# Optimization experiments

Measured on AMD Instinct MI355X. Metric: run time of the kernel, lower is better.

## Reference

```python
import jax, jax.numpy as jnp
from jax import lax
import numpy as np


D_MODEL = 2048
BATCH = 2
SEQ = 8192
DEPTH = 4

A_WIDTH = D_MODEL // 2
A_HEADS = 8
A_HEAD_DIM = A_WIDTH // A_HEADS
CONV_WIDTH = 4
LRU_C = 8.0
B_HEADS = 4
B_KEY_WIDTH = D_MODEL // 4
B_VAL_WIDTH = D_MODEL // 2
B_DK = B_KEY_WIDTH // B_HEADS
B_DV = B_VAL_WIDTH // B_HEADS
B_RANK = 16
GATE_NORMALIZER = 16.0
C_HEADS = 8
C_EXPAND = 128
C_KEY_WIDTH = C_HEADS * C_EXPAND
C_VAL_WIDTH = D_MODEL // 2
C_DV = C_VAL_WIDTH // C_HEADS
N_BRANCH = 3
CHUNK = 64
D_FF = 5632
EPS = 1e-6
EXP_CLIP = 80.0

IN_SPLITS = (A_WIDTH, A_WIDTH,
             B_KEY_WIDTH, B_KEY_WIDTH, B_VAL_WIDTH, B_VAL_WIDTH,
             B_RANK,
             C_KEY_WIDTH, C_KEY_WIDTH, C_VAL_WIDTH, C_VAL_WIDTH,
             N_BRANCH * D_MODEL)
IN_WIDTH = sum(IN_SPLITS)


def rms_norm(x, g):
    xf = x.astype(jnp.float32)
    y = xf * lax.rsqrt(jnp.mean(xf * xf, axis=-1, keepdims=True) + EPS)
    return (y * g.astype(jnp.float32)).astype(x.dtype)


def head_rms_norm(o, g):
    return o * lax.rsqrt(jnp.mean(o * o, axis=-1, keepdims=True) + EPS) * g.astype(jnp.float32)


def swiglu(h, w_gate, w_up, w_down):
    return (jax.nn.silu(h @ w_gate) * (h @ w_up)) @ w_down


def causal_depthwise_conv(x, w, b):
    s = x.shape[1]
    xp = jnp.pad(x, ((0, 0), (CONV_WIDTH - 1, 0), (0, 0)))
    out = b
    for k in range(CONV_WIDTH):
        out = out + xp[:, k:k + s] * w[k]
    return out


def rg_lru(x, w_a, b_a, w_x, b_x, lam):
    bsz, s, w = x.shape
    f32 = jnp.float32
    xf = x.astype(f32)
    xh = xf.reshape(bsz, s, A_HEADS, A_HEAD_DIM)
    r = jax.nn.sigmoid(jnp.einsum('bshi,hij->bshj', xh, w_a.astype(f32)).reshape(bsz, s, w) + b_a.astype(f32))
    i = jax.nn.sigmoid(jnp.einsum('bshi,hij->bshj', xh, w_x.astype(f32)).reshape(bsz, s, w) + b_x.astype(f32))
    log_a = -LRU_C * r * jax.nn.softplus(-lam.astype(f32))
    a = jnp.exp(log_a)
    u = jnp.sqrt(-jnp.expm1(2.0 * log_a)) * (i * xf)

    def combine(left, right):
        a1, b1 = left
        a2, b2 = right
        return a1 * a2, a2 * b1 + b2

    _, h = lax.associative_scan(combine, (a, u), axis=1)
    return h.astype(x.dtype)


def chunked_gated_linear_attention(q, k, v, log_f):
    bsz, s, h, dk = q.shape
    dv = v.shape[-1]
    n = s // CHUNK

    def to_chunks(t):
        return t.reshape(bsz, n, CHUNK, h, t.shape[-1]).transpose(1, 0, 3, 2, 4)

    causal = jnp.tril(jnp.ones((CHUNK, CHUNK), dtype=bool))[:, :, None]

    def step(state, inp):
        qc, kc, vc, gc = inp
        b = jnp.cumsum(gc, axis=2)
        diff = b[:, :, :, None, :] - b[:, :, None, :, :]
        decay = jnp.where(causal, jnp.exp(jnp.where(causal, diff, 0.0)), 0.0)
        scores = jnp.einsum('bhid,bhjd,bhijd->bhij', qc, kc, decay)
        o = (jnp.einsum('bhij,bhjv->bhiv', scores, vc)
             + jnp.einsum('bhid,bhdv->bhiv', qc * jnp.exp(b), state))
        b_last = b[:, :, -1:, :]
        state = (state * jnp.exp(b_last[:, :, 0, :, None])
                 + jnp.einsum('bhjd,bhjv->bhdv', kc * jnp.exp(b_last - b), vc))
        return state, o

    s0 = jnp.zeros((bsz, h, dk, dv), jnp.float32)
    _, o = lax.scan(step, s0, (to_chunks(q), to_chunks(k), to_chunks(v), to_chunks(log_f)))
    return o.transpose(1, 0, 3, 2, 4).reshape(bsz, s, h, dv)


def token_mixing(h, lb, w_in, conv_w, conv_b, lru_w_a, lru_b_a, lru_w_x, lru_b_x, lru_lambda,
                 gla_w2, gla_b2, gla_norm_g, hgrn_norm_g, w_br_a, w_br_b, w_br_c, w_out):
    bsz, s, _ = h.shape
    f32 = jnp.float32
    offsets = np.cumsum(IN_SPLITS)[:-1].tolist()
    (a_x, a_gate, b_q, b_k, b_v, b_g, b_lr,
     c_q, c_f, c_i, c_g, merge) = jnp.split(h @ w_in, offsets, axis=-1)

    a_conv = causal_depthwise_conv(a_x, conv_w, conv_b)
    y_a = jax.nn.gelu(a_gate) * rg_lru(a_conv, lru_w_a, lru_b_a, lru_w_x, lru_b_x, lru_lambda)

    q_b = b_q.astype(f32).reshape(bsz, s, B_HEADS, B_DK) * (B_DK ** -0.5)
    k_b = b_k.astype(f32).reshape(bsz, s, B_HEADS, B_DK)
    v_b = b_v.astype(f32).reshape(bsz, s, B_HEADS, B_DV)
    log_alpha = jax.nn.log_sigmoid((b_lr @ gla_w2 + gla_b2).astype(f32)) / GATE_NORMALIZER
    o_b = chunked_gated_linear_attention(q_b, k_b, v_b, log_alpha.reshape(bsz, s, B_HEADS, B_DK))
    y_b = (head_rms_norm(o_b, gla_norm_g).reshape(bsz, s, B_VAL_WIDTH)
           * jax.nn.silu(b_g.astype(f32))).astype(h.dtype)

    q_c = jax.nn.silu(c_q.astype(f32)).reshape(bsz, s, C_HEADS, C_EXPAND)
    f_logit = c_f.astype(f32)
    log_f = jax.nn.log_sigmoid(f_logit) + jnp.log1p(lb * jnp.exp(jnp.minimum(-f_logit, EXP_CLIP)))
    k_c = (1.0 - lb) * jax.nn.sigmoid(-f_logit)
    o_c = chunked_gated_linear_attention(
        q_c, k_c.reshape(bsz, s, C_HEADS, C_EXPAND),
        c_i.astype(f32).reshape(bsz, s, C_HEADS, C_DV), log_f.reshape(bsz, s, C_HEADS, C_EXPAND))
    y_c = (head_rms_norm(o_c, hgrn_norm_g).reshape(bsz, s, C_VAL_WIDTH)
           * jax.nn.sigmoid(c_g.astype(f32))).astype(h.dtype)

    g_a, g_b, g_c = jnp.split(jax.nn.sigmoid(merge), N_BRANCH, axis=-1)
    merged = g_a * (y_a @ w_br_a) + g_b * (y_b @ w_br_b) + g_c * (y_c @ w_br_c)
    return merged @ w_out


def setup_inputs(seed: int = 0) -> dict:
    key = jax.random.key(seed)
    ks = jax.random.split(key, 32)
    f32 = jnp.float32

    def w(k, shape, fan_in):
        return jax.random.normal(k, shape, f32) * (fan_in ** -0.5)

    def gain(k, shape):
        return 1.0 + 0.02 * jax.random.normal(k, shape, f32)

    def bias(k, shape):
        return 0.02 * jax.random.normal(k, shape, f32)

    L = DEPTH
    u = jax.random.uniform(ks[14], (L, A_WIDTH), f32, 0.9, 0.999)
    a0 = u ** (1.0 / LRU_C)
    lru_lambda = jnp.log(a0) - jnp.log1p(-a0)
    return {
        'x': jax.random.normal(ks[0], (BATCH, SEQ, D_MODEL), f32),
        'ffn1_pre_g': gain(ks[1], (L, D_MODEL)),
        'ffn1_w_gate': w(ks[2], (L, D_MODEL, D_FF), D_MODEL),
        'ffn1_w_up': w(ks[3], (L, D_MODEL, D_FF), D_MODEL),
        'ffn1_w_down': w(ks[4], (L, D_FF, D_MODEL), D_FF),
        'ffn1_post_g': gain(ks[5], (L, D_MODEL)),
        'mix_pre_g': gain(ks[6], (L, D_MODEL)),
        'w_in': w(ks[7], (L, D_MODEL, IN_WIDTH), D_MODEL),
        'conv_w': w(ks[8], (L, CONV_WIDTH, A_WIDTH), CONV_WIDTH),
        'conv_b': bias(ks[9], (L, A_WIDTH)),
        'lru_w_a': w(ks[10], (L, A_HEADS, A_HEAD_DIM, A_HEAD_DIM), A_HEAD_DIM),
        'lru_b_a': bias(ks[11], (L, A_WIDTH)),
        'lru_w_x': w(ks[12], (L, A_HEADS, A_HEAD_DIM, A_HEAD_DIM), A_HEAD_DIM),
        'lru_b_x': bias(ks[13], (L, A_WIDTH)),
        'lru_lambda': lru_lambda,
        'gla_w2': w(ks[15], (L, B_RANK, B_KEY_WIDTH), B_RANK),
        'gla_b2': bias(ks[16], (L, B_KEY_WIDTH)),
        'gla_norm_g': gain(ks[17], (L, B_DV)),
        'hgrn_lb_logits': jax.random.normal(ks[18], (L, C_KEY_WIDTH), f32),
        'hgrn_norm_g': gain(ks[19], (L, C_DV)),
        'w_br_a': w(ks[20], (L, A_WIDTH, D_MODEL), A_WIDTH),
        'w_br_b': w(ks[21], (L, B_VAL_WIDTH, D_MODEL), B_VAL_WIDTH),
        'w_br_c': w(ks[22], (L, C_VAL_WIDTH, D_MODEL), C_VAL_WIDTH),
        'w_out': w(ks[23], (L, D_MODEL, D_MODEL), D_MODEL),
        'mix_post_g': gain(ks[24], (L, D_MODEL)),
        'ffn2_pre_g': gain(ks[25], (L, D_MODEL)),
        'ffn2_w_gate': w(ks[26], (L, D_MODEL, D_FF), D_MODEL),
        'ffn2_w_up': w(ks[27], (L, D_MODEL, D_FF), D_MODEL),
        'ffn2_w_down': w(ks[28], (L, D_FF, D_MODEL), D_FF),
        'ffn2_post_g': gain(ks[29], (L, D_MODEL)),
    }


def reference(x, ffn1_pre_g, ffn1_w_gate, ffn1_w_up, ffn1_w_down, ffn1_post_g,
              mix_pre_g, w_in, conv_w, conv_b, lru_w_a, lru_b_a, lru_w_x, lru_b_x, lru_lambda,
              gla_w2, gla_b2, gla_norm_g, hgrn_lb_logits, hgrn_norm_g,
              w_br_a, w_br_b, w_br_c, w_out, mix_post_g,
              ffn2_pre_g, ffn2_w_gate, ffn2_w_up, ffn2_w_down, ffn2_post_g):
    lb_p = jax.nn.softmax(hgrn_lb_logits.astype(jnp.float32), axis=0)
    lb_all = jnp.cumsum(lb_p, axis=0) - lb_p[0:1]
    for l in range(DEPTH):
        x = x + 0.5 * rms_norm(swiglu(rms_norm(x, ffn1_pre_g[l]), ffn1_w_gate[l], ffn1_w_up[l],
                                      ffn1_w_down[l]), ffn1_post_g[l])
        mixed = token_mixing(rms_norm(x, mix_pre_g[l]), lb_all[l], w_in[l], conv_w[l], conv_b[l],
                             lru_w_a[l], lru_b_a[l], lru_w_x[l], lru_b_x[l], lru_lambda[l],
                             gla_w2[l], gla_b2[l], gla_norm_g[l], hgrn_norm_g[l],
                             w_br_a[l], w_br_b[l], w_br_c[l], w_out[l])
        x = x + rms_norm(mixed, mix_post_g[l])
        x = x + 0.5 * rms_norm(swiglu(rms_norm(x, ffn2_pre_g[l]), ffn2_w_gate[l], ffn2_w_up[l],
                                      ffn2_w_down[l]), ffn2_post_g[l])
    return x
```

## Files before the change

### kernel.hip

```cpp
#include <hip/hip_runtime.h>
#include <cstdio>
#include <cstdint>
#ifndef FP8_S0
#define FP8_S0 6
#endif
#ifndef FP8_F2_S0
#define FP8_F2_S0 7
#endif
#ifndef LRUA_G
#define LRUA_G 5
#endif
#ifndef LRUC_G
#define LRUC_G 6
#endif
#ifndef REP_M2
#define REP_M2 1
#endif
#ifndef REP_M4
#define REP_M4 1
#endif
#ifndef REP_M5
#define REP_M5 1
#endif
#ifndef REP_M6
// ... 143 lines not shown
        const int row0 = u.pm * BM + wr * 64 + fr, colt = wc * 32 + 8 * fq;
#pragma unroll
        for (int ai = 0; ai < 2; ++ai)
#pragma unroll
            for (int m = 0; m < 4; ++m) { const size_t row = (size_t)(row0 + ai * HALF + m * 16);
#pragma unroll
                for (int bj = 0; bj < 2; ++bj) { const f32x4 v0 = acc[ai][bj][m][0] * sc, v1 = acc[ai][bj][m][1] * sc; unsigned q[8];
#pragma unroll
                    for (int j = 0; j < 4; ++j) { const float s0 = 255.0f * __builtin_amdgcn_rcpf(1.0f + __builtin_amdgcn_exp2f(-1.44269504089f * __builtin_amdgcn_fmed3f(v0[j], -30.f, 30.f))) + 0.5f,
                                                              s1 = 255.0f * __builtin_amdgcn_rcpf(1.0f + __builtin_amdgcn_exp2f(-1.44269504089f * __builtin_amdgcn_fmed3f(v1[j], -30.f, 30.f))) + 0.5f;
                        q[j] = (unsigned)__builtin_amdgcn_fmed3f(s0, 1.0f, 255.0f); q[4 + j] = (unsigned)__builtin_amdgcn_fmed3f(s1, 1.0f, 255.0f); }
                    u32x2 w; w.x = q[0] | (q[1] << 8) | (q[2] << 16) | (q[3] << 24); w.y = q[4] | (q[5] << 8) | (q[6] << 16) | (q[7] << 24);
                    *(u32x2*)(Q + row * 6144 + u.pn * BM + colt + bj * HALF) = w; } }
    }
};
struct EpiGate8 {
    static constexpr bool PERM = true, AFTER_DRAIN = false, SEGMENTED = false;
    unsigned char* Q; const float* ba; const float* bx;
    __device__ __forceinline__ void operator()(const f32x4 (&acc)[2][2][4][2], const Unit& u, int wr, int wc, int fr, int fq) const {
        const int row0 = u.pm * BM + wr * 64 + fr, colt = wc * 32 + 8 * fq, ch = u.pn * HALF + colt;
        float b[2][8];
#pragma unroll
        for (int k = 0; k < 8; ++k) { b[0][k] = ba[ch + k]; b[1][k] = bx[ch + k]; }
#pragma unroll
        for (int ai = 0; ai < 2; ++ai)
#pragma unroll
            for (int m = 0; m < 4; ++m) { unsigned char* rowp = Q + (size_t)(row0 + ai * HALF + m * 16) * 2048 + u.pn * BM + colt;
#pragma unroll
                for (int bj = 0; bj < 2; ++bj) { const f32x4 v0 = acc[ai][bj][m][0], v1 = acc[ai][bj][m][1]; unsigned q[8];
#pragma unroll
// ... 24 lines not shown
struct EpiSwiGLU8 {
    static constexpr bool PERM = true, AFTER_DRAIN = false, SEGMENTED = false;
    bf16_t* O; int ldc; float sc; unsigned char* O8; float s8; PG8_LAS unsigned* mx;
    __device__ __forceinline__ void operator()(const f32x4 (&acc)[2][2][4][2], const Unit& u, int wr, int wc, int fr, int fq) const {
        const int row0 = u.pm * BM + wr * 64 + fr, col0 = u.pn * HALF + wc * 32 + 8 * fq;
        float lm = 0.f;
#pragma unroll
        for (int ai = 0; ai < 2; ++ai)
#pragma unroll
            for (int m = 0; m < 4; ++m) { const size_t ro = (size_t)(row0 + ai * HALF + m * 16) * ldc + col0;
                float r[8];
#pragma unroll
                for (int n = 0; n < 2; ++n)
#pragma unroll
                    for (int j = 0; j < 4; ++j) { const float g = acc[ai][0][m][n][j] * sc, up = acc[ai][1][m][n][j] * sc; r[n * 4 + j] = g * sigmoidf_fast(g) * up; }
                if (O8) {
#pragma unroll
                    for (int k = 0; k < 8; ++k) r[k] = __builtin_amdgcn_fmed3f(r[k] * s8, -448.0f, 448.0f);
                    u32x2 w; w.x = cvt_pk4_fp8(r[0], r[1], r[2], r[3]); w.y = cvt_pk4_fp8(r[4], r[5], r[6], r[7]); *(u32x2*)(O8 + ro) = w; }
                else {
#pragma unroll
                    for (int k = 0; k < 8; ++k) lm = fmaxf(lm, fabsf(r[k]));
                    u32x4 w; w.x = cvt_pk_bf16(r[0], r[1]); w.y = cvt_pk_bf16(r[2], r[3]); w.z = cvt_pk_bf16(r[4], r[5]); w.w = cvt_pk_bf16(r[6], r[7]);
                    *(u32x4*)(O + ro) = w; } }
        if (!O8 && mx) {
#pragma unroll
            for (int o = 1; o < 64; o <<= 1) lm = fmaxf(lm, __shfl_xor(lm, o));
            if ((fr | fq) == 0) __hip_atomic_fetch_max(mx, __float_as_uint(lm), __ATOMIC_RELAXED, __HIP_MEMORY_SCOPE_WORKGROUP);
            asm volatile("s_waitcnt lgkmcnt(0)" ::: "memory"); }
    }
};
struct EpiRaw8 {
    static constexpr bool PERM = true, AFTER_DRAIN = false, SEGMENTED = false;
    bf16_t* O; int ldc; float sc;
    __device__ __forceinline__ void operator()(const f32x4 (&acc)[2][2][4][2], const Unit& u, int wr, int wc, int fr, int fq) const {
        const int row0 = u.pm * BM + wr * 64 + fr, col0 = u.pn * BM + wc * 32 + 8 * fq;
#pragma unroll
        for (int ai = 0; ai < 2; ++ai)
#pragma unroll
            for (int m = 0; m < 4; ++m) { bf16_t* rowp = O + (size_t)(row0 + ai * HALF + m * 16) * ldc + col0;
// ... 180 lines not shown
#ifndef H_PITCH
#define H_PITCH 2048
#endif
constexpr int HP = H_PITCH;
constexpr float EPS = 1e-6f;
constexpr size_t MiB = 1u << 20;
constexpr size_t WS_CTL = 0, CTL_ZERO_BYTES = 1 * MiB;
constexpr size_t WS_LB = 1 * MiB;
constexpr size_t WS_CA = 2 * MiB, WS_CH = 3 * MiB, WS_HIN = 4 * MiB, WS_LDT = 5 * MiB;
constexpr size_t WS_W = 8 * MiB, WL_STRIDE = 217 * MiB;
constexpr size_t WL_GU1 = 0, WL_D1 = 44 * MiB, WL_IN = 66 * MiB, WL_GT = 127 * MiB, WL_BR = 131 * MiB, WL_OUT = 143 * MiB, WL_GU2 = 151 * MiB, WL_D2 = 195 * MiB;
constexpr size_t WS_MGQ = (1068 + 288) * MiB;
constexpr size_t WS_XH = 940 * MiB, WS_XL = 1004 * MiB;
constexpr size_t WS_H = 876 * MiB, WS_Y = (1068 + 256) * MiB  , WS_P = 1068 * MiB, WS_YA = 1556 * MiB, WS_YB = 1588 * MiB, WS_YC = 1620 * MiB, WS_XC = 1652 * MiB, WS_GT = 1684 * MiB, WS_MG = 1748 * MiB, WS_SLOC = 1812 * MiB, WS_GG = 1844 * MiB, WS_SIN = 1876 * MiB, WS_END = 1908 * MiB;
static_assert(WS_W + 4 * WL_STRIDE <= WS_H && WS_P + (size_t)M * PW * 2 <= WS_YA, "ws map");
constexpr int CW_TMO = 0, CW_CODE = 1, CW_WMAX = 64  , CW_SMAX = CW_WMAX + 8  , CW_BAR = 4096;
constexpr size_t WS_H8 = 1036 * MiB;
constexpr int RING_OFF = 0, RING_BYTES = 131072;
constexpr int LDSCTL_OFF = 149504, MISC_OFF = LDSCTL_OFF + 320;
constexpr int LDS_BYTES = 155648;

#define GAS __attribute__((address_space(1)))
#define LAS __attribute__((address_space(3)))
typedef unsigned short bf16;
typedef unsigned v4u __attribute__((ext_vector_type(4)));
typedef unsigned v2u __attribute__((ext_vector_type(2)));
typedef float f32x4 __attribute__((ext_vector_type(4)));
typedef float f32x2 __attribute__((ext_vector_type(2)));
typedef GAS unsigned gu32;
static_assert(FP8_F2_S0 >= 2 * NL - 1 && FP8_F2_S0 - 1 >= FP8_S0, "fp8 down GEMM: only the last FFN, and the half-step before it must be an fp8 gate|up step");
#define RLX_AGENT __ATOMIC_RELAXED, __HIP_MEMORY_SCOPE_AGENT
#define LDS_WAIT() asm volatile("s_waitcnt lgkmcnt(0)" ::: "memory")
#define VM_WAIT() asm volatile("s_waitcnt vmcnt(0)" ::: "memory")
typedef float f32x2_t __attribute__((ext_vector_type(2))); typedef __bf16 bf16x2_t __attribute__((ext_vector_type(2)));
__device__ __forceinline__ unsigned pk2(float lo, float hi) { f32x2_t v = {lo, hi}; bf16x2_t b = __builtin_convertvector(v, bf16x2_t); return __builtin_bit_cast(unsigned, b); }
__device__ __forceinline__ unsigned f2bf(float f) { return pk2(f, 0.f) & 0xffffu; }
__device__ __forceinline__ float bf2f(unsigned short b) { return __uint_as_float(((unsigned)b) << 16); }
__device__ __forceinline__ float blo(unsigned w) { return __uint_as_float(w << 16); }
__device__ __forceinline__ float bhi(unsigned w) { return __uint_as_float(w & 0xffff0000u); }
__device__ __forceinline__ float fexp(float x) { return __builtin_amdgcn_exp2f(1.44269504089f * x); }
__device__ __forceinline__ float flog(float x) { return 0.69314718056f * __builtin_amdgcn_logf(x); }
__device__ __forceinline__ float frcp(float x) { return __builtin_amdgcn_rcpf(x); }
__device__ __forceinline__ float sigm(float x) { return frcp(1.0f + __builtin_amdgcn_exp2f(-1.44269504089f * x)); }
__device__ __forceinline__ float log_sigm(float x) { return fminf(x, 0.f) - flog(1.0f + fexp(-fabsf(x))); }
__device__ __forceinline__ float gelu_tanh(float x) { const float u = 0.7978845608028654f * (x + 0.044715f * x * x * x); const float t = 1.0f - 2.0f * frcp(fexp(2.0f * u) + 1.0f); return 0.5f * x * (1.0f + t); }
// ... 90 lines not shown
__device__ __forceinline__ float wscale(const unsigned char* ws, int slot) { const gu32* c = (const gu32*)(ws + WS_CTL);
    const float amax = __uint_as_float(c[CW_WMAX + slot]), s0 = fp8_scale(FP8_HEAD * __uint_as_float(c[CW_SMAX + slot])); return amax * s0 <= 448.0f ? s0 : fp8_scale(amax); }
__device__ __forceinline__ float h8_scale(const float* g, int ln) {
    float gm = 0.f;
#pragma unroll
    for (int j = 0; j < 4; ++j) { const f32x4 a = ((const GAS f32x4*)g)[2 * (64 * j + ln)], b = ((const GAS f32x4*)g)[2 * (64 * j + ln) + 1];
        gm = fmaxf(gm, fmaxf(fmaxf(fmaxf(fabsf(a.x), fabsf(a.y)), fmaxf(fabsf(a.z), fabsf(a.w))), fmaxf(fmaxf(fabsf(b.x), fabsf(b.y)), fmaxf(fabsf(b.z), fabsf(b.w))))); }
#pragma unroll
    for (int o = 1; o < 64; o <<= 1) gm = fmaxf(gm, __shfl_xor(gm, o));
    return fp8_scale(45.2548339959f * gm);
}
template <int MAP> __device__ __forceinline__ int dest_row(int n) {
    if (MAP == 1) return 256 * (n >> 7) + (n & 127);
    if (MAP == 2) return 256 * (n >> 7) + 128 + (n & 127);
    if (MAP == 3) return n < 5120 ? n : (n < 5136 ? 15360 + (n - 5120) : n - 16);
    if (MAP == 4) return n - 9232;
    return n;
}
template <int MAP> __device__ __forceinline__ void p0_item(const float* W, int K, int N, bf16* WT, LAS float* scr, int item, int lane) {
    const int nblk = (N + 31) / 32, kb = item / nblk, nb = item % nblk, k0 = 64 * kb, n0 = 32 * nb;
    const int nn = n0 + (lane & 31); const bool okr = nn < N;
#pragma unroll
    for (int i = 0; i < 32; ++i) { const int kk = 2 * i + (lane >> 5); scr[kk * 33 + (lane & 31)] = okr ? W[(size_t)(k0 + kk) * N + nn] : 0.f; }
    LDS_WAIT(); asm volatile("" ::: "memory");
    const int c = lane & 7;
#pragma unroll
    for (int j = 0; j < 4; ++j) { const int n = (lane >> 3) + 8 * j; const LAS float* s = scr + (8 * c) * 33 + n;
        v4u o; o.x = pk2(s[0 * 33], s[1 * 33]); o.y = pk2(s[2 * 33], s[3 * 33]); o.z = pk2(s[4 * 33], s[5 * 33]); o.w = pk2(s[6 * 33], s[7 * 33]);
        if (n0 + n < N && !(MAP == 3 && n0 + n >= 9232)) __builtin_nontemporal_store(o, (GAS v4u*)(WT + (size_t)dest_row<MAP>(n0 + n) * K + k0 + 8 * c)); }
    LDS_WAIT(); asm volatile("" ::: "memory");
// ... 423 lines not shown

    for (int rep = 0; rep < REP_P0; ++rep)
    if (lo <= 0 && 0 < hi) {
        PH_SETUP
        LAS float* scr = (LAS float*)(F.lds + RING_OFF + F.wave * 16384);
        const int gw = F.vcu * NWAVES + F.wave, NGW = F.G * NWAVES;
        int wslot = -1; float wmax = 0.f, s0c = 0.f;
#define WMAX_FLUSH() do { if (wslot >= 0) { for (int o = 1; o < 64; o <<= 1) wmax = fmaxf(wmax, __shfl_xor(wmax, o)); if (F.lane == 0) __hip_atomic_fetch_max((unsigned*)(ws + WS_CTL) + CW_WMAX + wslot, __float_as_uint(wmax), RLX_AGENT); } } while (0)
#define SLOT_ENTER(sl, SAMPLE) do { if (wslot != (sl)) { WMAX_FLUSH(); wslot = (sl); wmax = 0.f; float sm = (SAMPLE); for (int o = 1; o < 64; o <<= 1) sm = fmaxf(sm, __shfl_xor(sm, o)); s0c = fp8_scale(FP8_HEAD * sm); \
            if (F.lane == 0) __hip_atomic_fetch_max((unsigned*)(ws + WS_CTL) + CW_SMAX + wslot, __float_as_uint(sm), RLX_AGENT); } } while (0)
        for (int it = gw; it < NL * I_LAYER; it += NGW) {
            const int l = it / I_LAYER; int r = it % I_LAYER;
            unsigned char* wl = ws + WS_W + (size_t)l * WL_STRIDE;
            const size_t oGU = (size_t)l * D * FF, oD = (size_t)l * FF * D;
            if (r < 2 * I_GATE) { const bool up = r >= I_GATE; const int ri = up ? r - I_GATE : r;
                if (2 * l >= FP8_S0) { SLOT_ENTER(4 + 2 * l - FP8_S0, p0_absmax_item(A->in[2] + oGU, D, FF, 0, F.lane, 0));
                    wmax = fmaxf(wmax, up ? p0_item8<2>(A->in[3] + oGU, D, FF, wl + WL_GU1, scr, ri, F.lane, s0c) : p0_item8<1>(A->in[2] + oGU, D, FF, wl + WL_GU1, scr, ri, F.lane, s0c)); }
                else if (up) p0_item<2>(A->in[3] + oGU, D, FF, (bf16*)(wl + WL_GU1), scr, ri, F.lane); else p0_item<1>(A->in[2] + oGU, D, FF, (bf16*)(wl + WL_GU1), scr, ri, F.lane);
                continue; } r -= 2 * I_GATE;
            if (r < I_DOWN) { p0_item<0>(A->in[4] + oD, FF, D, (bf16*)(wl + WL_D1), scr, r, F.lane); continue; } r -= I_DOWN;
            if (r < 2 * I_GATE) { const bool up = r >= I_GATE; const int ri = up ? r - I_GATE : r;
                if (2 * l + 1 >= FP8_S0) { SLOT_ENTER(4 + 2 * l + 1 - FP8_S0, p0_absmax_item(A->in[26] + oGU, D, FF, 0, F.lane, 0));
                    wmax = fmaxf(wmax, up ? p0_item8<2>(A->in[27] + oGU, D, FF, wl + WL_GU2, scr, ri, F.lane, s0c) : p0_item8<1>(A->in[26] + oGU, D, FF, wl + WL_GU2, scr, ri, F.lane, s0c)); }
                else if (up) p0_item<2>(A->in[27] + oGU, D, FF, (bf16*)(wl + WL_GU2), scr, ri, F.lane); else p0_item<1>(A->in[26] + oGU, D, FF, (bf16*)(wl + WL_GU2), scr, ri, F.lane);
                continue; } r -= 2 * I_GATE;
            if (r < I_DOWN) { if (2 * l + 1 >= FP8_F2_S0) { SLOT_ENTER(6, p0_absmax_item(A->in[28] + oD, FF, D, 0, F.lane, 0)); wmax = fmaxf(wmax, p0_item8<0>(A->in[28] + oD, FF, D, wl + WL_D2, scr, r, F.lane, s0c)); }
                else p0_item<0>(A->in[28] + oD, FF, D, (bf16*)(wl + WL_D2), scr, r, F.lane);
                continue; } r -= I_DOWN;
            if (r < I_IN) { const float* wi = A->in[7] + (size_t)l * D * IN_W;
                if (r % NBLK_IN <= MG_NB0) p0_item<3>(wi, D, IN_W, (bf16*)(wl + WL_IN), scr, r, F.lane);
                if (r % NBLK_IN >= MG_NB0) { SLOT_ENTER(l, p0_absmax_item(wi, D, IN_W, MG_NB0 + 1, F.lane, MG_N0)); wmax = fmaxf(wmax, p0_item8<4>(wi, D, IN_W, wl + WL_IN + WL_IN8, scr, r, F.lane, s0c)); }
                continue; } r -= I_IN;
            if (r < 3 * I_BR) { const int br = r / I_BR; p0_item<0>(A->in[20 + br] + (size_t)l * 1024 * D, 1024, D, (bf16*)(wl + WL_BR) + (size_t)br * D * 1024, scr, r % I_BR, F.lane); continue; } r -= 3 * I_BR;
            p0_item<0>(A->in[23] + (size_t)l * D * D, D, D, (bf16*)(wl + WL_OUT), scr, r, F.lane);
        }
        WMAX_FLUSH();
#undef WMAX_FLUSH
#undef SLOT_ENTER
        const int gt = F.vcu * 512 + F.tid, NT = F.G * 512;
        for (int i = gt; i < NL * 2048 * 32; i += NT) { const int l = i / (2048 * 32), r = i % (2048 * 32), n = r >> 5, k8 = (r & 31) * 8;
            const int h = n >> 8, g = (n >> 7) & 1, j = n & 127, hp = 2 * (h >> 1) + (k8 >> 7), i0 = k8 & 127;
            v4u o = (v4u){0u, 0u, 0u, 0u};
            if (hp == h) { const float* w = (g ? A->in[12] : A->in[10]) + (size_t)l * 8 * 128 * 128 + (size_t)h * 128 * 128 + (size_t)i0 * 128 + j;
                o.x = pk2(w[0], w[128]); o.y = pk2(w[256], w[384]); o.z = pk2(w[512], w[640]); o.w = pk2(w[768], w[896]); }
            *(GAS v4u*)((bf16*)(ws + WS_W + (size_t)l * WL_STRIDE + WL_GT) + (size_t)n * 256 + k8) = o; }
        if (gt < 1024) { float* LB = WSP(float, WS_LB); const float* lg = A->in[18]; float v0 = lg[gt], v1 = lg[1024 + gt], v2 = lg[2048 + gt], v3 = lg[3072 + gt];
            const float mx = fmaxf(fmaxf(v0, v1), fmaxf(v2, v3)); v0 = expf(v0 - mx); v1 = expf(v1 - mx); v2 = expf(v2 - mx); v3 = expf(v3 - mx);
            const float inv = 1.f / (v0 + v1 + v2 + v3);
            LB[gt] = 0.f; LB[1024 + gt] = v1 * inv; LB[2048 + gt] = (v1 + v2) * inv; LB[3072 + gt] = (v1 + v2 + v3) * inv; }
        rowpass(F, A->in[0], nullptr, nullptr, nullptr, nullptr, nullptr, nullptr, nullptr, 0.f, A->in[1], WSP(bf16, WS_H));
        GRID_BAR();
    }
    if (lo <= 0 && 0 < hi) {
        PH_SETUP
        LAS float* scr = (LAS float*)(F.lds + RING_OFF + F.wave * 16384);
        const int gw = F.vcu * NWAVES + F.wave, NGW = F.G * NWAVES;
        bool redo = false;
        for (int l = 0; l < NL; ++l) { if (wscale_ok(ws, l)) continue; redo = true; const float sW = wscale(ws, l);
            for (int it = gw; it < I_MG; it += NGW) { const int kb = it / (NBLK_IN - MG_NB0), nb = MG_NB0 + it % (NBLK_IN - MG_NB0);
                (void)p0_item8<4>(A->in[7] + (size_t)l * D * IN_W, D, IN_W, ws + WS_W + (size_t)l * WL_STRIDE + WL_IN + WL_IN8, scr, kb * NBLK_IN + nb, F.lane, sW); } }
        for (int hs = FP8_S0; hs < 2 * NL; ++hs) { if (wscale_ok(ws, 4 + hs - FP8_S0)) continue; redo = true; const float sW = wscale(ws, 4 + hs - FP8_S0); const int l = hs >> 1, f = hs & 1;
            unsigned char* w8 = ws + WS_W + (size_t)l * WL_STRIDE + (f ? WL_GU2 : WL_GU1);
            for (int it = gw; it < 2 * I_GATE; it += NGW) {
                if (it < I_GATE) (void)p0_item8<1>((f ? A->in[26] : A->in[2]) + (size_t)l * D * FF, D, FF, w8, scr, it, F.lane, sW);
                else (void)p0_item8<2>((f ? A->in[27] : A->in[3]) + (size_t)l * D * FF, D, FF, w8, scr, it - I_GATE, F.lane, sW); } }
        if (FP8_F2_S0 < 2 * NL && !wscale_ok(ws, 6)) { redo = true; const float sW = wscale(ws, 6);
            for (int it = gw; it < I_DOWN; it += NGW) (void)p0_item8<0>(A->in[28] + (size_t)(NL - 1) * FF * D, FF, D, ws + WS_W + (size_t)(NL - 1) * WL_STRIDE + WL_D2, scr, it, F.lane, sW); }
        if (redo && hi > 1) GRID_BAR();
    }

    int ph = 1;
#define PH_BEGIN if (lo <= ph && ph < hi) { PH_SETUP unsigned char* wl = ws + WS_W + (size_t)l * WL_STRIDE; (void)wl;
#define PH_END(last) if (!(last) && ph + 1 < hi) GRID_BAR(); } ++ph;
#pragma unroll 1
    for (int s = 0; s < 2 * NL; ++s) {
        const int l = s >> 1, f = s & 1;
        for (int rep = 0; rep < REP_F1; ++rep) { if (rep) --ph;
        PH_BEGIN
            if (s >= FP8_S0) {
                pg8::Gemm g{WSP(bf16, WS_H8), (const bf16*)(wl + (f ? WL_GU2 : WL_GU1)), M, 2 * FF, D / 2, D / 2}; pg8::StaticOrder S; S.init(M, 2 * FF, F.G, F.bx);
                const float sc = 1.0f / (h8_scale((f ? A->in[25] : A->in[1]) + (size_t)l * D, F.lane) * wscale(ws, 4 + s - FP8_S0));
                const bool track = (s == FP8_F2_S0 - 1), out8 = (s >= FP8_F2_S0);
                LAS unsigned* mxw = (LAS unsigned*)(F.lds + MISC_OFF + 1024);
                if (F.tid == 0) *mxw = 0u;
                const float s8 = out8 ? fp8_scale(4.0f * __uint_as_float(((const gu32*)(ws + WS_CTL))[CW_WMAX + 7])) : 0.f;
                pg8::EpiSwiGLU8 E{WSP(bf16, WS_P), FF, sc, out8 ? WSP(unsigned char, WS_P) : nullptr, s8, track ? mxw : nullptr};
                pg8::gemm_phase<pg8::EpiSwiGLU8, pg8::StaticOrder, GEMM_ALIGN, GEMM_SP2, 0, true>(F.lds + RING_OFF, g, S, E);
                if (track && F.tid == 0) __hip_atomic_fetch_max((unsigned*)(ws + WS_CTL) + CW_WMAX + 7, *mxw, RLX_AGENT);
            } else {
            pg8::Gemm g{WSP(bf16, WS_H), (const bf16*)(wl + (f ? WL_GU2 : WL_GU1)), M, 2 * FF, D, HP}; pg8::StaticOrder S; S.init(M, 2 * FF, F.G, F.bx);
            pg8::EpiSwiGLU E{WSP(bf16, WS_P), FF};
            pg8::gemm_phase<pg8::EpiSwiGLU, pg8::StaticOrder, GEMM_ALIGN, GEMM_SP2, HP == D ? 0 : HP>(F.lds + RING_OFF, g, S, E);
            }
        PH_END(false) }
        for (int rep = 0; rep < REP_F2; ++rep) { if (rep) --ph;
        PH_BEGIN
            if (s >= FP8_F2_S0) {
                pg8::Gemm g{WSP(bf16, WS_P), (const bf16*)(wl + WL_D2), M, D, FF / 2, FF / 2}; pg8::StaticOrder S; S.init(M, D, F.G, F.bx);
                const float sc = 1.0f / (fp8_scale(4.0f * __uint_as_float(((const gu32*)(ws + WS_CTL))[CW_WMAX + 7])) * wscale(ws, 6));
                pg8::EpiRaw8 E{WSP(bf16, WS_Y), D, sc};
                pg8::gemm_phase<pg8::EpiRaw8, pg8::StaticOrder, GEMM_ALIGN, GEMM_SP2, 0, true>(F.lds + RING_OFF, g, S, E);
            } else {
            pg8::Gemm g{WSP(bf16, WS_P), (const bf16*)(wl + (f ? WL_D2 : WL_D1)), M, D, FF, FF}; pg8::StaticOrder S; S.init(M, D, F.G, F.bx);
            pg8::EpiRawBf16 E{WSP(bf16, WS_Y), D};
            pg8::gemm_phase<pg8::EpiRawBf16, pg8::StaticOrder, GEMM_ALIGN, GEMM_SP2>(F.lds + RING_OFF, g, S, E);
            }
        PH_END(false) }
        for (int rep = 0; rep < REP_RP; ++rep) { if (rep) --ph;
        PH_BEGIN
            const float* gpost = A->in[f ? 29 : 5] + (size_t)l * D;
            const float* gpre = f ? (l + 1 < NL ? A->in[1] + (size_t)(l + 1) * D : nullptr) : A->in[6] + (size_t)l * D;
            const bool lastp = (s == 2 * NL - 1);
            rowpass(F, (s == 0) ? A->in[0] : nullptr, WSP(unsigned short, WS_XH), WSP(unsigned char, WS_XL), WSP(bf16, WS_Y), lastp ? A->out : nullptr, WSP(unsigned short, WS_XH), WSP(unsigned char, WS_XL), gpost, 0.5f, gpre, (gpre && !(f == 1 && s + 1 >= FP8_S0)) ? WSP(bf16, WS_H) : nullptr, (f == 0 || (gpre && s + 1 >= FP8_S0)) ? WSP(unsigned char, WS_H8) : nullptr);
        PH_END(s == 2 * NL - 1 && rep == REP_RP - 1) }
        if (f == 0) {
            for (int rep = 0; rep < REP_M1; ++rep) { if (rep) --ph;
        PH_BEGIN
                { pg8::Gemm g{WSP(bf16, WS_H), (const bf16*)(wl + WL_IN), M, PW, D, HP}; pg8::StaticOrder S; S.init(M, PW, F.G, F.bx);
                  pg8::EpiWin E{WSP(bf16, WS_P), PW, WSP(float, WS_LB) + l * 1024};
                  pg8::gemm_phase<pg8::EpiWin, pg8::StaticOrder, GEMM_ALIGN, GEMM_SP2, HP == D ? 0 : HP>(F.lds + RING_OFF, g, S, E); }
                { Frame F2 = mkframe(lds, (gu32*)(ws + WS_CTL));
                  pg8::Gemm g{WSP(bf16, WS_H8), (const bf16*)(wl + WL_IN + WL_IN8), M, 6144, D / 2, D / 2}; pg8::StaticOrder S; S.init(M, 6144, F2.G, F2.bx);
                  const float sc = 1.0f / (h8_scale(A->in[6] + (size_t)l * D, F2.lane) * wscale(ws, l));
                  pg8::EpiWinGate E{WSP(unsigned char, WS_MGQ), sc};
                  pg8::gemm_phase<pg8::EpiWinGate, pg8::StaticOrder, GEMM_ALIGN, GEMM_SP2, 0, true>(F2.lds + RING_OFF, g, S, E); }
            PH_END(false) }
            for (int rep = 0; rep < REP_M3; ++rep) { if (rep) --ph;
            PH_BEGIN
                { Frame F2 = mkframe(lds, (gu32*)(ws + WS_CTL));
                  lrgg_phase(F2, WSP(bf16, WS_H), (const bf16*)(wl + WL_IN) + (size_t)NIN * D, A->in[15] + (size_t)l * 16 * 512, A->in[16] + l * 512, WSP(float, WS_GG));
                  pg8::GateOrder S2; S2.init(M, 2048, F2.G, F2.bx); pg8::Unit u;
#pragma unroll 1
                  for (int i = 0; S2.next(i, u); ++i) conv_item(WSP(bf16, WS_P), A->in[8] + (size_t)l * 4 * 1024, A->in[9] + (size_t)l * 1024, WSP(bf16, WS_XC), 256 * (u.pn >> 1) + 8 * (F2.tid & 31), 256 * u.pm + 16 * (F2.tid >> 5));
                  VM_WAIT(); __syncthreads(); }
                int kgate = 256; asm volatile("" : "+s"(kgate));
                pg8::Gemm g{WSP(bf16, WS_XC), (const bf16*)(wl + WL_GT), M, 2048, kgate, 1024}; pg8::GateOrder S; S.init(M, 2048, F.G, F.bx);
                pg8::EpiGate8 E{WSP(unsigned char, WS_GT), A->in[11] + l * 1024, A->in[13] + l * 1024};
                pg8::gemm_phase<pg8::EpiGate8, pg8::GateOrder, GEMM_ALIGN, GEMM_SP2, 1024>(F.lds + RING_OFF, g, S, E);
            PH_END(false) }
            for (int rep = 0; rep < REP_M4; ++rep) { if (rep) --ph;
// ... 58 lines not shown
```

Before: 13.01 ms.

## Widen FP8 FFN steps and keep layer-0 mixer input projection in bf16

Lowers the FP8 start thresholds so one more gate/up GEMM and more down-projection GEMMs run in FP8. Per-step control-word slots for weight and activation scales are generalized so any half-step can hold FP8 down weights. Layer 0's input projection now runs as a single bf16 GEMM with a fused epilogue covering both the window and gate outputs, replacing the split bf16 plus FP8 pair. The aim is to cut GEMM time on the FFN steps with FP8 throughput, at some accuracy risk from the extra FP8 quantization.

```diff
diff --git a/kernel.hip b/kernel.hip
--- a/kernel.hip
+++ b/kernel.hip
@@ -2,10 +2,13 @@
 #include <cstdio>
 #include <cstdint>
 #ifndef FP8_S0
-#define FP8_S0 6
+#define FP8_S0 5
 #endif
 #ifndef FP8_F2_S0
-#define FP8_F2_S0 7
+#define FP8_F2_S0 6
+#endif
+#ifndef G8_L0
+#define G8_L0 1
 #endif
 #ifndef LRUA_G
 #define LRUA_G 5
@@ -181,6 +184,43 @@
                     *(u32x2*)(Q + row * 6144 + u.pn * BM + colt + bj * HALF) = w; } }
     }
 };
+struct EpiWinFull {
+    static constexpr bool PERM = true, AFTER_DRAIN = false, SEGMENTED = false;
+    bf16_t* O; int ldc; unsigned char* Q; const float* lb;
+    __device__ __forceinline__ void operator()(const f32x4 (&acc)[2][2][4][2], const Unit& u, int wr, int wc, int fr, int fq) const {
+        const int row0 = u.pm * BM + wr * 64 + fr, colt = wc * 32 + 8 * fq; const bool gate = u.pn >= 36;
+        const int kind = (u.pn == 8 || u.pn == 9) ? 1 : ((u.pn >= 20 && u.pn < 24) ? 2 : ((u.pn >= 24 && u.pn < 28) ? 3 : 0));
+        float lbv[2][8];
+#pragma unroll
+        for (int bj = 0; bj < 2; ++bj)
+#pragma unroll
+            for (int k = 0; k < 8; ++k) lbv[bj][k] = kind == 3 ? lb[(u.pn - 24) * BM + bj * HALF + colt + k] : 0.f;
+#pragma unroll
+        for (int ai = 0; ai < 2; ++ai)
+#pragma unroll
+            for (int m = 0; m < 4; ++m) { const size_t row = (size_t)(row0 + ai * HALF + m * 16);
+#pragma unroll
+                for (int bj = 0; bj < 2; ++bj) { const f32x4 v0 = acc[ai][bj][m][0], v1 = acc[ai][bj][m][1];
+                    if (gate) { unsigned q[8];
+#pragma unroll
+                        for (int j = 0; j < 4; ++j) { const float s0 = 255.0f * __builtin_amdgcn_rcpf(1.0f + __builtin_amdgcn_exp2f(-1.44269504089f * __builtin_amdgcn_fmed3f(v0[j], -30.f, 30.f))) + 0.5f,
+                                                                  s1 = 255.0f * __builtin_amdgcn_rcpf(1.0f + __builtin_amdgcn_exp2f(-1.44269504089f * __builtin_amdgcn_fmed3f(v1[j], -30.f, 30.f))) + 0.5f;
+                            q[j] = (unsigned)__builtin_amdgcn_fmed3f(s0, 1.0f, 255.0f); q[4 + j] = (unsigned)__builtin_amdgcn_fmed3f(s1, 1.0f, 255.0f); }
+                        u32x2 w; w.x = q[0] | (q[1] << 8) | (q[2] << 16) | (q[3] << 24); w.y = q[4] | (q[5] << 8) | (q[6] << 16) | (q[7] << 24);
+                        *(u32x2*)(Q + row * 6144 + (u.pn - 36) * BM + colt + bj * HALF) = w; }
+                    else { f32x4 x0 = v0, x1 = v1;
+                        if (kind == 1) { x0 = x0 * 0.08838834764831845f; x1 = x1 * 0.08838834764831845f; }
+                        else if (kind == 2) {
+#pragma unroll
+                            for (int j = 0; j < 4; ++j) { x0[j] = x0[j] * sigmoidf_fast(x0[j]); x1[j] = x1[j] * sigmoidf_fast(x1[j]); } }
+                        else if (kind == 3) {
+#pragma unroll
+                            for (int j = 0; j < 4; ++j) { const float la = lbv[bj][j], lc = lbv[bj][4 + j];
+                                x0[j] = 0.69314718056f * __builtin_amdgcn_logf(la + (1.0f - la) * sigmoidf_fast(x0[j])); x1[j] = 0.69314718056f * __builtin_amdgcn_logf(lc + (1.0f - lc) * sigmoidf_fast(x1[j])); } }
+                        u32x4 w; w.x = cvt_pk_bf16(x0[0], x0[1]); w.y = cvt_pk_bf16(x0[2], x0[3]); w.z = cvt_pk_bf16(x1[0], x1[1]); w.w = cvt_pk_bf16(x1[2], x1[3]);
+                        *(u32x4*)(O + row * ldc + u.pn * BM + colt + bj * HALF) = w; } } }
+    }
+};
 struct EpiGate8 {
     static constexpr bool PERM = true, AFTER_DRAIN = false, SEGMENTED = false;
     unsigned char* Q; const float* ba; const float* bx;
@@ -235,16 +275,16 @@
                 for (int n = 0; n < 2; ++n)
 #pragma unroll
                     for (int j = 0; j < 4; ++j) { const float g = acc[ai][0][m][n][j] * sc, up = acc[ai][1][m][n][j] * sc; r[n * 4 + j] = g * sigmoidf_fast(g) * up; }
+#pragma unroll
+                for (int k = 0; k < 8; ++k) lm = fmaxf(lm, fabsf(r[k]));
                 if (O8) {
 #pragma unroll
                     for (int k = 0; k < 8; ++k) r[k] = __builtin_amdgcn_fmed3f(r[k] * s8, -448.0f, 448.0f);
                     u32x2 w; w.x = cvt_pk4_fp8(r[0], r[1], r[2], r[3]); w.y = cvt_pk4_fp8(r[4], r[5], r[6], r[7]); *(u32x2*)(O8 + ro) = w; }
                 else {
-#pragma unroll
-                    for (int k = 0; k < 8; ++k) lm = fmaxf(lm, fabsf(r[k]));
                     u32x4 w; w.x = cvt_pk_bf16(r[0], r[1]); w.y = cvt_pk_bf16(r[2], r[3]); w.z = cvt_pk_bf16(r[4], r[5]); w.w = cvt_pk_bf16(r[6], r[7]);
                     *(u32x4*)(O + ro) = w; } }
-        if (!O8 && mx) {
+        if (mx) {
 #pragma unroll
             for (int o = 1; o < 64; o <<= 1) lm = fmaxf(lm, __shfl_xor(lm, o));
             if ((fr | fq) == 0) __hip_atomic_fetch_max(mx, __float_as_uint(lm), __ATOMIC_RELAXED, __HIP_MEMORY_SCOPE_WORKGROUP);
@@ -455,7 +495,7 @@
 constexpr size_t WS_XH = 940 * MiB, WS_XL = 1004 * MiB;
 constexpr size_t WS_H = 876 * MiB, WS_Y = (1068 + 256) * MiB  , WS_P = 1068 * MiB, WS_YA = 1556 * MiB, WS_YB = 1588 * MiB, WS_YC = 1620 * MiB, WS_XC = 1652 * MiB, WS_GT = 1684 * MiB, WS_MG = 1748 * MiB, WS_SLOC = 1812 * MiB, WS_GG = 1844 * MiB, WS_SIN = 1876 * MiB, WS_END = 1908 * MiB;
 static_assert(WS_W + 4 * WL_STRIDE <= WS_H && WS_P + (size_t)M * PW * 2 <= WS_YA, "ws map");
-constexpr int CW_TMO = 0, CW_CODE = 1, CW_WMAX = 64  , CW_SMAX = CW_WMAX + 8  , CW_BAR = 4096;
+constexpr int CW_TMO = 0, CW_CODE = 1, CW_WMAX = 64  , CW_SMAX = CW_WMAX + 16  , CW_BAR = 4096;
 constexpr size_t WS_H8 = 1036 * MiB;
 constexpr int RING_OFF = 0, RING_BYTES = 131072;
 constexpr int LDSCTL_OFF = 149504, MISC_OFF = LDSCTL_OFF + 320;
@@ -469,7 +509,11 @@
 typedef float f32x4 __attribute__((ext_vector_type(4)));
 typedef float f32x2 __attribute__((ext_vector_type(2)));
 typedef GAS unsigned gu32;
-static_assert(FP8_F2_S0 >= 2 * NL - 1 && FP8_F2_S0 - 1 >= FP8_S0, "fp8 down GEMM: only the last FFN, and the half-step before it must be an fp8 gate|up step");
+static_assert(FP8_F2_S0 - 1 >= FP8_S0 && FP8_S0 >= 1 && FP8_S0 <= 2 * NL, "fp8 down GEMM: the half-step before it must be an fp8 gate|up step");
+__host__ __device__ constexpr int SL_GU(int s) { return 4 + s - FP8_S0; }
+__host__ __device__ constexpr int SL_DN(int s) { return 4 + (2 * NL - FP8_S0) + (s - FP8_F2_S0); }
+__host__ __device__ constexpr int SL_ACT(int s) { return 4 + (2 * NL - FP8_S0) + (2 * NL - FP8_F2_S0) + (s - FP8_F2_S0); }
+static_assert(SL_ACT(2 * NL) <= 16, "control-word slots");
 #define RLX_AGENT __ATOMIC_RELAXED, __HIP_MEMORY_SCOPE_AGENT
 #define LDS_WAIT() asm volatile("s_waitcnt lgkmcnt(0)" ::: "memory")
 #define VM_WAIT() asm volatile("s_waitcnt vmcnt(0)" ::: "memory")
@@ -590,6 +634,7 @@
     if (MAP == 1) return 256 * (n >> 7) + (n & 127);
     if (MAP == 2) return 256 * (n >> 7) + 128 + (n & 127);
     if (MAP == 3) return n < 5120 ? n : (n < 5136 ? 15360 + (n - 5120) : n - 16);
+    if (MAP == 5) return n < 5120 ? n : (n < 5136 ? 15360 + (n - 5120) : n - 16);
     if (MAP == 4) return n - 9232;
     return n;
 }
@@ -1043,20 +1088,23 @@
             unsigned char* wl = ws + WS_W + (size_t)l * WL_STRIDE;
             const size_t oGU = (size_t)l * D * FF, oD = (size_t)l * FF * D;
             if (r < 2 * I_GATE) { const bool up = r >= I_GATE; const int ri = up ? r - I_GATE : r;
-                if (2 * l >= FP8_S0) { SLOT_ENTER(4 + 2 * l - FP8_S0, p0_absmax_item(A->in[2] + oGU, D, FF, 0, F.lane, 0));
+                if (2 * l >= FP8_S0) { SLOT_ENTER(SL_GU(2 * l), p0_absmax_item(A->in[2] + oGU, D, FF, 0, F.lane, 0));
                     wmax = fmaxf(wmax, up ? p0_item8<2>(A->in[3] + oGU, D, FF, wl + WL_GU1, scr, ri, F.lane, s0c) : p0_item8<1>(A->in[2] + oGU, D, FF, wl + WL_GU1, scr, ri, F.lane, s0c)); }
                 else if (up) p0_item<2>(A->in[3] + oGU, D, FF, (bf16*)(wl + WL_GU1), scr, ri, F.lane); else p0_item<1>(A->in[2] + oGU, D, FF, (bf16*)(wl + WL_GU1), scr, ri, F.lane);
                 continue; } r -= 2 * I_GATE;
-            if (r < I_DOWN) { p0_item<0>(A->in[4] + oD, FF, D, (bf16*)(wl + WL_D1), scr, r, F.lane); continue; } r -= I_DOWN;
+            if (r < I_DOWN) { if (2 * l >= FP8_F2_S0) { SLOT_ENTER(SL_DN(2 * l), p0_absmax_item(A->in[4] + oD, FF, D, 0, F.lane, 0)); wmax = fmaxf(wmax, p0_item8<0>(A->in[4] + oD, FF, D, wl + WL_D1, scr, r, F.lane, s0c)); }
+                else p0_item<0>(A->in[4] + oD, FF, D, (bf16*)(wl + WL_D1), scr, r, F.lane);
+                continue; } r -= I_DOWN;
             if (r < 2 * I_GATE) { const bool up = r >= I_GATE; const int ri = up ? r - I_GATE : r;
-                if (2 * l + 1 >= FP8_S0) { SLOT_ENTER(4 + 2 * l + 1 - FP8_S0, p0_absmax_item(A->in[26] + oGU, D, FF, 0, F.lane, 0));
+                if (2 * l + 1 >= FP8_S0) { SLOT_ENTER(SL_GU(2 * l + 1), p0_absmax_item(A->in[26] + oGU, D, FF, 0, F.lane, 0));
                     wmax = fmaxf(wmax, up ? p0_item8<2>(A->in[27] + oGU, D, FF, wl + WL_GU2, scr, ri, F.lane, s0c) : p0_item8<1>(A->in[26] + oGU, D, FF, wl + WL_GU2, scr, ri, F.lane, s0c)); }
                 else if (up) p0_item<2>(A->in[27] + oGU, D, FF, (bf16*)(wl + WL_GU2), scr, ri, F.lane); else p0_item<1>(A->in[26] + oGU, D, FF, (bf16*)(wl + WL_GU2), scr, ri, F.lane);
                 continue; } r -= 2 * I_GATE;
-            if (r < I_DOWN) { if (2 * l + 1 >= FP8_F2_S0) { SLOT_ENTER(6, p0_absmax_item(A->in[28] + oD, FF, D, 0, F.lane, 0)); wmax = fmaxf(wmax, p0_item8<0>(A->in[28] + oD, FF, D, wl + WL_D2, scr, r, F.lane, s0c)); }
+            if (r < I_DOWN) { if (2 * l + 1 >= FP8_F2_S0) { SLOT_ENTER(SL_DN(2 * l + 1), p0_absmax_item(A->in[28] + oD, FF, D, 0, F.lane, 0)); wmax = fmaxf(wmax, p0_item8<0>(A->in[28] + oD, FF, D, wl + WL_D2, scr, r, F.lane, s0c)); }
                 else p0_item<0>(A->in[28] + oD, FF, D, (bf16*)(wl + WL_D2), scr, r, F.lane);
                 continue; } r -= I_DOWN;
             if (r < I_IN) { const float* wi = A->in[7] + (size_t)l * D * IN_W;
+                if (l < G8_L0) { p0_item<5>(wi, D, IN_W, (bf16*)(wl + WL_IN), scr, r, F.lane); continue; }
                 if (r % NBLK_IN <= MG_NB0) p0_item<3>(wi, D, IN_W, (bf16*)(wl + WL_IN), scr, r, F.lane);
                 if (r % NBLK_IN >= MG_NB0) { SLOT_ENTER(l, p0_absmax_item(wi, D, IN_W, MG_NB0 + 1, F.lane, MG_N0)); wmax = fmaxf(wmax, p0_item8<4>(wi, D, IN_W, wl + WL_IN + WL_IN8, scr, r, F.lane, s0c)); }
                 continue; } r -= I_IN;
@@ -1085,16 +1133,16 @@
         LAS float* scr = (LAS float*)(F.lds + RING_OFF + F.wave * 16384);
         const int gw = F.vcu * NWAVES + F.wave, NGW = F.G * NWAVES;
         bool redo = false;
-        for (int l = 0; l < NL; ++l) { if (wscale_ok(ws, l)) continue; redo = true; const float sW = wscale(ws, l);
+        for (int l = G8_L0; l < NL; ++l) { if (wscale_ok(ws, l)) continue; redo = true; const float sW = wscale(ws, l);
             for (int it = gw; it < I_MG; it += NGW) { const int kb = it / (NBLK_IN - MG_NB0), nb = MG_NB0 + it % (NBLK_IN - MG_NB0);
                 (void)p0_item8<4>(A->in[7] + (size_t)l * D * IN_W, D, IN_W, ws + WS_W + (size_t)l * WL_STRIDE + WL_IN + WL_IN8, scr, kb * NBLK_IN + nb, F.lane, sW); } }
-        for (int hs = FP8_S0; hs < 2 * NL; ++hs) { if (wscale_ok(ws, 4 + hs - FP8_S0)) continue; redo = true; const float sW = wscale(ws, 4 + hs - FP8_S0); const int l = hs >> 1, f = hs & 1;
+        for (int hs = FP8_S0; hs < 2 * NL; ++hs) { if (wscale_ok(ws, SL_GU(hs))) continue; redo = true; const float sW = wscale(ws, SL_GU(hs)); const int l = hs >> 1, f = hs & 1;
             unsigned char* w8 = ws + WS_W + (size_t)l * WL_STRIDE + (f ? WL_GU2 : WL_GU1);
             for (int it = gw; it < 2 * I_GATE; it += NGW) {
                 if (it < I_GATE) (void)p0_item8<1>((f ? A->in[26] : A->in[2]) + (size_t)l * D * FF, D, FF, w8, scr, it, F.lane, sW);
                 else (void)p0_item8<2>((f ? A->in[27] : A->in[3]) + (size_t)l * D * FF, D, FF, w8, scr, it - I_GATE, F.lane, sW); } }
-        if (FP8_F2_S0 < 2 * NL && !wscale_ok(ws, 6)) { redo = true; const float sW = wscale(ws, 6);
-            for (int it = gw; it < I_DOWN; it += NGW) (void)p0_item8<0>(A->in[28] + (size_t)(NL - 1) * FF * D, FF, D, ws + WS_W + (size_t)(NL - 1) * WL_STRIDE + WL_D2, scr, it, F.lane, sW); }
+        for (int hs = FP8_F2_S0; hs < 2 * NL; ++hs) { if (wscale_ok(ws, SL_DN(hs))) continue; redo = true; const float sW = wscale(ws, SL_DN(hs)); const int l = hs >> 1, f = hs & 1;
+            for (int it = gw; it < I_DOWN; it += NGW) (void)p0_item8<0>((f ? A->in[28] : A->in[4]) + (size_t)l * FF * D, FF, D, ws + WS_W + (size_t)l * WL_STRIDE + (f ? WL_D2 : WL_D1), scr, it, F.lane, sW); }
         if (redo && hi > 1) GRID_BAR();
     }
 
@@ -1108,14 +1156,14 @@
         PH_BEGIN
             if (s >= FP8_S0) {
                 pg8::Gemm g{WSP(bf16, WS_H8), (const bf16*)(wl + (f ? WL_GU2 : WL_GU1)), M, 2 * FF, D / 2, D / 2}; pg8::StaticOrder S; S.init(M, 2 * FF, F.G, F.bx);
-                const float sc = 1.0f / (h8_scale((f ? A->in[25] : A->in[1]) + (size_t)l * D, F.lane) * wscale(ws, 4 + s - FP8_S0));
-                const bool track = (s == FP8_F2_S0 - 1), out8 = (s >= FP8_F2_S0);
+                const float sc = 1.0f / (h8_scale((f ? A->in[25] : A->in[1]) + (size_t)l * D, F.lane) * wscale(ws, SL_GU(s)));
+                const bool track = (s + 1 >= FP8_F2_S0 && s + 1 < 2 * NL), out8 = (s >= FP8_F2_S0);
                 LAS unsigned* mxw = (LAS unsigned*)(F.lds + MISC_OFF + 1024);
                 if (F.tid == 0) *mxw = 0u;
-                const float s8 = out8 ? fp8_scale(4.0f * __uint_as_float(((const gu32*)(ws + WS_CTL))[CW_WMAX + 7])) : 0.f;
+                const float s8 = out8 ? fp8_scale(4.0f * __uint_as_float(((const gu32*)(ws + WS_CTL))[CW_WMAX + SL_ACT(s)])) : 0.f;
                 pg8::EpiSwiGLU8 E{WSP(bf16, WS_P), FF, sc, out8 ? WSP(unsigned char, WS_P) : nullptr, s8, track ? mxw : nullptr};
                 pg8::gemm_phase<pg8::EpiSwiGLU8, pg8::StaticOrder, GEMM_ALIGN, GEMM_SP2, 0, true>(F.lds + RING_OFF, g, S, E);
-                if (track && F.tid == 0) __hip_atomic_fetch_max((unsigned*)(ws + WS_CTL) + CW_WMAX + 7, *mxw, RLX_AGENT);
+                if (track && F.tid == 0) __hip_atomic_fetch_max((unsigned*)(ws + WS_CTL) + CW_WMAX + SL_ACT(s + 1), *mxw, RLX_AGENT);
             } else {
             pg8::Gemm g{WSP(bf16, WS_H), (const bf16*)(wl + (f ? WL_GU2 : WL_GU1)), M, 2 * FF, D, HP}; pg8::StaticOrder S; S.init(M, 2 * FF, F.G, F.bx);
             pg8::EpiSwiGLU E{WSP(bf16, WS_P), FF};
@@ -1125,8 +1173,8 @@
         for (int rep = 0; rep < REP_F2; ++rep) { if (rep) --ph;
         PH_BEGIN
             if (s >= FP8_F2_S0) {
-                pg8::Gemm g{WSP(bf16, WS_P), (const bf16*)(wl + WL_D2), M, D, FF / 2, FF / 2}; pg8::StaticOrder S; S.init(M, D, F.G, F.bx);
-                const float sc = 1.0f / (fp8_scale(4.0f * __uint_as_float(((const gu32*)(ws + WS_CTL))[CW_WMAX + 7])) * wscale(ws, 6));
+                pg8::Gemm g{WSP(bf16, WS_P), (const bf16*)(wl + (f ? WL_D2 : WL_D1)), M, D, FF / 2, FF / 2}; pg8::StaticOrder S; S.init(M, D, F.G, F.bx);
+                const float sc = 1.0f / (fp8_scale(4.0f * __uint_as_float(((const gu32*)(ws + WS_CTL))[CW_WMAX + SL_ACT(s)])) * wscale(ws, SL_DN(s)));
                 pg8::EpiRaw8 E{WSP(bf16, WS_Y), D, sc};
                 pg8::gemm_phase<pg8::EpiRaw8, pg8::StaticOrder, GEMM_ALIGN, GEMM_SP2, 0, true>(F.lds + RING_OFF, g, S, E);
             } else {
@@ -1140,11 +1188,16 @@
             const float* gpost = A->in[f ? 29 : 5] + (size_t)l * D;
             const float* gpre = f ? (l + 1 < NL ? A->in[1] + (size_t)(l + 1) * D : nullptr) : A->in[6] + (size_t)l * D;
             const bool lastp = (s == 2 * NL - 1);
-            rowpass(F, (s == 0) ? A->in[0] : nullptr, WSP(unsigned short, WS_XH), WSP(unsigned char, WS_XL), WSP(bf16, WS_Y), lastp ? A->out : nullptr, WSP(unsigned short, WS_XH), WSP(unsigned char, WS_XL), gpost, 0.5f, gpre, (gpre && !(f == 1 && s + 1 >= FP8_S0)) ? WSP(bf16, WS_H) : nullptr, (f == 0 || (gpre && s + 1 >= FP8_S0)) ? WSP(unsigned char, WS_H8) : nullptr);
+            rowpass(F, (s == 0) ? A->in[0] : nullptr, WSP(unsigned short, WS_XH), WSP(unsigned char, WS_XL), WSP(bf16, WS_Y), lastp ? A->out : nullptr, WSP(unsigned short, WS_XH), WSP(unsigned char, WS_XL), gpost, 0.5f, gpre, (gpre && !(f == 1 && s + 1 >= FP8_S0)) ? WSP(bf16, WS_H) : nullptr, ((f == 0 && l >= G8_L0) || (f == 1 && gpre && s + 1 >= FP8_S0)) ? WSP(unsigned char, WS_H8) : nullptr);
         PH_END(s == 2 * NL - 1 && rep == REP_RP - 1) }
         if (f == 0) {
             for (int rep = 0; rep < REP_M1; ++rep) { if (rep) --ph;
         PH_BEGIN
+                if (l < G8_L0) {
+                  pg8::Gemm g{WSP(bf16, WS_H), (const bf16*)(wl + WL_IN), M, NIN, D, HP}; pg8::StaticOrder S; S.init(M, NIN, F.G, F.bx);
+                  pg8::EpiWinFull E{WSP(bf16, WS_P), PW, WSP(unsigned char, WS_MGQ), WSP(float, WS_LB) + l * 1024};
+                  pg8::gemm_phase<pg8::EpiWinFull, pg8::StaticOrder, GEMM_ALIGN, GEMM_SP2, HP == D ? 0 : HP>(F.lds + RING_OFF, g, S, E);
+                } else {
                 { pg8::Gemm g{WSP(bf16, WS_H), (const bf16*)(wl + WL_IN), M, PW, D, HP}; pg8::StaticOrder S; S.init(M, PW, F.G, F.bx);
                   pg8::EpiWin E{WSP(bf16, WS_P), PW, WSP(float, WS_LB) + l * 1024};
                   pg8::gemm_phase<pg8::EpiWin, pg8::StaticOrder, GEMM_ALIGN, GEMM_SP2, HP == D ? 0 : HP>(F.lds + RING_OFF, g, S, E); }
@@ -1153,6 +1206,7 @@
                   const float sc = 1.0f / (h8_scale(A->in[6] + (size_t)l * D, F2.lane) * wscale(ws, l));
                   pg8::EpiWinGate E{WSP(unsigned char, WS_MGQ), sc};
                   pg8::gemm_phase<pg8::EpiWinGate, pg8::StaticOrder, GEMM_ALIGN, GEMM_SP2, 0, true>(F2.lds + RING_OFF, g, S, E); }
+                }
             PH_END(false) }
             for (int rep = 0; rep < REP_M3; ++rep) { if (rep) --ph;
             PH_BEGIN
```

After: 12.70 ms. -2.4%, faster.
